# Performance work log

Measured on AMD Instinct MI355X. Metric: run time of the kernel, lower is better.

## Reference

```python
import math
import jax
import jax.numpy as jnp
from jax import lax


D_MODEL = 1024
BATCH = 16
SEQ = 256
DEPTH = 2
DEC_BATCH = 2
DEC_SEQ = 1024

GRID_W = 64
D_MIX = D_MODEL
CHUNK = 128
N_DIR = 2
EPS = 1e-6
SSD_INNER = D_MIX // 2
SSD_HEAD_DIM = 64
SSD_HEADS = SSD_INNER // SSD_HEAD_DIM
SSD_GROUPS = 2
SSD_STATE = 128
SSD_CONV = 5
SSD_CONV_DIM = SSD_INNER + 2 * SSD_GROUPS * SSD_STATE
SGU_DIM = D_MIX // 4
SGU_HEADS = 4
SGU_HEAD_DIM = SGU_DIM // SGU_HEADS
S5_DIM = D_MIX // 4
S5_GROUP_CH = 16
S5_GROUPS = S5_DIM // S5_GROUP_CH
S5_STATE = 64
D_FF = 4 * D_MODEL
OFF_Z = 0
OFF_XBC = OFF_Z + SSD_INNER
OFF_DT = OFF_XBC + SSD_CONV_DIM
OFF_SGU = OFF_DT + N_DIR * SSD_HEADS
OFF_S5 = OFF_SGU + 2 * SGU_DIM
IN_DIM = OFF_S5 + S5_DIM


def rmsnorm(x, g):
    xf = x.astype(jnp.float32)
    y = xf * lax.rsqrt(jnp.mean(xf * xf, axis=-1, keepdims=True) + EPS)
    return (y * g.astype(jnp.float32)).astype(x.dtype)


def centred_depthwise_conv(x, w, b):
    pad = (SSD_CONV - 1) // 2
    y = lax.conv_general_dilated(x, w[:, None, :], window_strides=(1,), padding=[(pad, pad)],
                                 dimension_numbers=('NWC', 'WIO', 'NWC'),
                                 feature_group_count=x.shape[-1])
    return y + b


def ssd_scan(x, dt, a, bm, cm, h0):
    b_, L, H, P = x.shape
    nc = L // CHUNK
    R = H // SSD_GROUPS
    x = x.reshape(b_, nc, CHUNK, SSD_GROUPS, R, P)
    dt = dt.reshape(b_, nc, CHUNK, SSD_GROUPS, R)
    bm = bm.reshape(b_, nc, CHUNK, SSD_GROUPS, SSD_STATE)
    cm = cm.reshape(b_, nc, CHUNK, SSD_GROUPS, SSD_STATE)
    a_cum = jnp.cumsum(dt * a.reshape(SSD_GROUPS, R), axis=2)
    xdt = x * dt[..., None]
    seg = a_cum[:, :, :, None] - a_cum[:, :, None, :]
    lower = jnp.tril(jnp.ones((CHUNK, CHUNK), dtype=bool))[:, :, None, None]
    lmat = jnp.exp(jnp.where(lower, seg, -jnp.inf))
    cb = jnp.einsum('bcqgn,bckgn->bcqkg', cm, bm)
    y_diag = jnp.einsum('bcqkg,bcqkgr,bckgrp->bcqgrp', cb, lmat, xdt)
    decay_to_end = jnp.exp(a_cum[:, :, -1:] - a_cum)
    chunk_states = jnp.einsum('bckgn,bckgr,bckgrp->bcgrpn', bm, decay_to_end, xdt)
    chunk_decay = jnp.exp(a_cum[:, :, -1])

    def step(h, inp):
        dec, st = inp
        return dec[..., None, None] * h + st, h

    h_final, h_prev = lax.scan(step, h0.reshape(b_, SSD_GROUPS, R, P, SSD_STATE),
                               (jnp.moveaxis(chunk_decay, 1, 0), jnp.moveaxis(chunk_states, 1, 0)))
    h_prev = jnp.moveaxis(h_prev, 0, 1)
    y_off = jnp.einsum('bcqgn,bcgrpn,bcqgr->bcqgrp', cm, h_prev, jnp.exp(a_cum))
    y = (y_diag + y_off).reshape(b_, L, H, P)
    return y, h_final.reshape(b_, H, P, SSD_STATE)


def ssd_mixer(s, p, h0):
    dtype = s.dtype
    b_, L, _ = s.shape
    f32 = jnp.float32
    z = s[..., OFF_Z:OFF_XBC]
    xbc = jax.nn.silu(centred_depthwise_conv(s[..., OFF_XBC:OFF_DT], p['ssd_conv_w'], p['ssd_conv_b'])).astype(f32)
    gn = SSD_GROUPS * SSD_STATE
    xs = xbc[..., :SSD_INNER].reshape(b_, L, SSD_HEADS, SSD_HEAD_DIM)
    bm = xbc[..., SSD_INNER:SSD_INNER + gn].reshape(b_, L, SSD_GROUPS, SSD_STATE)
    cm = xbc[..., SSD_INNER + gn:].reshape(b_, L, SSD_GROUPS, SSD_STATE)
    dt = jax.nn.softplus(s[..., OFF_DT:OFF_SGU].astype(f32).reshape(b_, L, N_DIR, SSD_HEADS)
                         + p['ssd_dt_bias'].astype(f32))
    a = -jnp.exp(p['ssd_a_log'].astype(f32))
    flip = lambda t: jnp.flip(t, axis=1)
    y_f, h_f = ssd_scan(xs, dt[:, :, 0], a[0], bm, cm, h0[:, 0])
    y_b, h_b = ssd_scan(flip(xs), flip(dt[:, :, 1]), a[1], flip(bm), flip(cm), h0[:, 1])
    y = y_f + flip(y_b) + p['ssd_d'].astype(f32)[:, None] * xs
    y = y.reshape(b_, L, SSD_INNER) * jax.nn.silu(z.astype(f32))
    y = rmsnorm(y, p['ssd_norm_g']).astype(dtype)
    return y, jnp.stack([h_f, h_b], axis=1)


def sgu_mixer(uv, p):
    uv = jax.nn.gelu(uv)
    u, v = uv[..., :SGU_DIM], uv[..., SGU_DIM:]
    v = rmsnorm(v, p['sgu_norm_g'])
    b_, L, _ = v.shape
    v = v.reshape(b_, L // CHUNK, CHUNK, SGU_HEADS, SGU_HEAD_DIM)
    mix = (jnp.einsum('hqk,bckhd->bcqhd', p['sgu_w'], v)
           + jnp.swapaxes(p['sgu_b'], 0, 1)[None, None, :, :, None])
    return u * mix.reshape(b_, L, SGU_DIM)


def to_col_major(u):
    b_, L, C = u.shape
    rows = L // GRID_W
    return u.reshape(b_, rows, GRID_W, C).transpose(0, 2, 1, 3).reshape(b_, L, C)


def from_col_major(u):
    b_, L, C = u.shape
    rows = L // GRID_W
    return u.reshape(b_, GRID_W, rows, C).transpose(0, 2, 1, 3).reshape(b_, L, C)


def s5_scan(bu, lam_bar, h0):
    a = jnp.broadcast_to(lam_bar, bu.shape)

    def combine(left, right):
        a_l, b_l = left
        a_r, b_r = right
        return a_r * a_l, a_r * b_l + b_r

    a_cum, b_cum = lax.associative_scan(combine, (a, bu), axis=1)
    h = a_cum * h0[:, None] + b_cum
    return h, h[:, -1]


def s5_mixer(u, p, h0, column_major):
    dtype = u.dtype
    f32 = jnp.float32
    if column_major:
        u = to_col_major(u)
    b_, L, _ = u.shape
    uf = u.astype(f32).reshape(b_, L, S5_GROUPS, S5_GROUP_CH)
    b_mat = lax.complex(p['s5_b_re'].astype(f32), p['s5_b_im'].astype(f32))
    c_mat = lax.complex(p['s5_c_re'].astype(f32), p['s5_c_im'].astype(f32))
    h_sum = 0.0
    finals = []
    for d in range(N_DIR):
        lam = lax.complex(p['s5_lambda_re'][d].astype(f32), p['s5_lambda_im'][d].astype(f32))
        step = jnp.exp(p['s5_log_dt'][d].astype(f32))[:, None]
        lam_bar = jnp.exp(lam * step)
        b_bar = ((lam_bar - 1.0) / lam)[..., None] * b_mat
        u_d = uf if d == 0 else jnp.flip(uf, axis=1)
        bu = jnp.einsum('gsc,blgc->blgs', b_bar, u_d.astype(jnp.complex64))
        h, h_last = s5_scan(bu, lam_bar, h0[:, d])
        h_sum = h_sum + (h if d == 0 else jnp.flip(h, axis=1))
        finals.append(h_last)
    y = jnp.real(jnp.einsum('gcs,blgs->blgc', c_mat, h_sum))
    y = y + p['s5_d'].astype(f32).reshape(S5_GROUPS, S5_GROUP_CH) * uf
    y = jax.nn.gelu(y.reshape(b_, L, S5_DIM))
    y = y * jax.nn.sigmoid(y @ p['s5_glu_w'].astype(f32) + p['s5_glu_b'].astype(f32))
    y = y.astype(dtype)
    if column_major:
        y = from_col_major(y)
    return y, jnp.stack(finals, axis=1)


def trunk_layer(x, mod, p, h0_ssd, h0_s5, latent):
    shift1, scale1, gate1, shift2, scale2, gate2 = jnp.split(mod, 6, axis=-1)
    h = rmsnorm(x, p['norm1_g']) * (1 + scale1) + shift1
    proj = h @ p['w_in']
    y_ssd, hs_ssd = ssd_mixer(proj[..., :OFF_SGU], p, h0_ssd)
    y_sgu = sgu_mixer(proj[..., OFF_SGU:OFF_S5], p)
    y_s5, hs_s5 = s5_mixer(proj[..., OFF_S5:], p, h0_s5, latent)
    mixed = jnp.concatenate([y_ssd, y_sgu, y_s5], axis=-1)
    x = x + gate1 * (mixed @ p['w_out'])
    h = rmsnorm(x, p['norm2_g']) * (1 + scale2) + shift2
    x = x + gate2 * (jnp.square(jax.nn.relu(h @ p['ffn_w1'])) @ p['ffn_w2'])
    return x, hs_ssd, hs_s5


def setup_inputs(seed: int = 0) -> dict:
    key = jax.random.key(seed)
    ks = iter(jax.random.split(key, 48))
    f32 = jnp.float32

    def nrm(shape, scale):
        return scale * jax.random.normal(next(ks), shape, f32)

    lo, hi = math.log(1e-3), math.log(1e-1)
    x_prompt = nrm((BATCH, SEQ, D_MODEL), 1.0)
    x_sample = nrm((DEC_BATCH, DEC_SEQ, D_MODEL), 1.0)
    state_ssd = nrm((DEC_BATCH, DEPTH, N_DIR, SSD_HEADS, SSD_HEAD_DIM, SSD_STATE), 0.5)
    state_s5_re = nrm((DEC_BATCH, DEPTH, N_DIR, S5_GROUPS, S5_STATE), 0.5)
    state_s5_im = nrm((DEC_BATCH, DEPTH, N_DIR, S5_GROUPS, S5_STATE), 0.5)
    c = nrm((DEC_BATCH, D_MODEL), 1.0)
    c_ctx = nrm((D_MODEL,), 1.0)
    ada_w = nrm((DEPTH, D_MODEL, 6 * D_MODEL), 0.3 * D_MODEL ** -0.5)
    ada_b = nrm((DEPTH, 6 * D_MODEL), 0.01)
    norm1_g = 1.0 + nrm((DEPTH, D_MODEL), 0.01)
    norm2_g = 1.0 + nrm((DEPTH, D_MODEL), 0.01)
    w_in = nrm((DEPTH, D_MODEL, IN_DIM), D_MODEL ** -0.5)
    ssd_conv_w = nrm((DEPTH, SSD_CONV, SSD_CONV_DIM), SSD_CONV ** -0.5)
    ssd_conv_b = nrm((DEPTH, SSD_CONV_DIM), 0.01)
    dt0 = jnp.exp(jax.random.uniform(next(ks), (DEPTH, N_DIR, SSD_HEADS), f32, lo, hi))
    ssd_dt_bias = dt0 + jnp.log(-jnp.expm1(-dt0))
    ssd_a_log = jnp.log(jax.random.uniform(next(ks), (DEPTH, N_DIR, SSD_HEADS), f32, 1.0, 16.0))
    ssd_d = 1.0 + nrm((DEPTH, SSD_HEADS), 0.01)
    ssd_norm_g = 1.0 + nrm((DEPTH, SSD_INNER), 0.01)
    sgu_norm_g = 1.0 + nrm((DEPTH, SGU_DIM), 0.01)
    sgu_w = nrm((DEPTH, SGU_HEADS, CHUNK, CHUNK), CHUNK ** -0.5)
    sgu_b = 1.0 + nrm((DEPTH, SGU_HEADS, CHUNK), 0.01)
    s5_lambda_re = -0.5 + nrm((DEPTH, N_DIR, S5_GROUPS, S5_STATE), 0.01)
    s5_lambda_im = math.pi * jnp.arange(S5_STATE, dtype=f32) + nrm((DEPTH, N_DIR, S5_GROUPS, S5_STATE), 0.01)
    s5_log_dt = jax.random.uniform(next(ks), (DEPTH, N_DIR, S5_GROUPS), f32, lo, hi)
    s5_b_re = nrm((DEPTH, S5_GROUPS, S5_STATE, S5_GROUP_CH), (2 * S5_GROUP_CH) ** -0.5)
    s5_b_im = nrm((DEPTH, S5_GROUPS, S5_STATE, S5_GROUP_CH), (2 * S5_GROUP_CH) ** -0.5)
    s5_c_re = nrm((DEPTH, S5_GROUPS, S5_GROUP_CH, S5_STATE), (2 * S5_STATE) ** -0.5)
    s5_c_im = nrm((DEPTH, S5_GROUPS, S5_GROUP_CH, S5_STATE), (2 * S5_STATE) ** -0.5)
    s5_d = nrm((DEPTH, S5_DIM), 1.0)
    s5_glu_w = nrm((DEPTH, S5_DIM, S5_DIM), S5_DIM ** -0.5)
    s5_glu_b = nrm((DEPTH, S5_DIM), 0.01)
    w_out = nrm((DEPTH, D_MIX, D_MODEL), D_MIX ** -0.5)
    ffn_w1 = nrm((DEPTH, D_MODEL, D_FF), D_MODEL ** -0.5)
# ... rest of the reference not shown
```

## Files before the change

kernel.hip:

```cpp
#include <hip/hip_runtime.h>
#include <hip/hip_cooperative_groups.h>
#include <cstdio>
namespace cg = cooperative_groups;

#define DUP 0
#ifndef COOP
#define COOP 1
#endif

typedef unsigned short u16;
typedef __attribute__((ext_vector_type(8))) short bf16x8;
typedef __attribute__((ext_vector_type(4))) float f32x4;
typedef __attribute__((ext_vector_type(4))) unsigned int u32x4;
typedef __attribute__((ext_vector_type(2))) unsigned int u32x2;

constexpr int T_TOK = 6144;
constexpr int DM = 1024;
constexpr int IN_DIM = 2320;
constexpr int IN_PAD = 2432;
constexpr int DFF = 4096;
constexpr int SMEM_BYTES = 143360;

constexpr size_t OFF_WIN_T = 0;
constexpr size_t OFF_WOUT_T = OFF_WIN_T + (size_t)2 * IN_PAD * 1024 * 2;
// ... 106 lines not shown

__device__ __forceinline__ void transpose_tile(const float* src, int K, int N, u16* dst, int k0, int n0, char* smem) {
  float* tile = (float*)smem;
  const int tid = otid();
#pragma unroll
  for (int i = 0; i < 4; ++i) {
    int k = (tid >> 4) + 32 * i, n4 = tid & 15;
    int n = n0 + n4 * 4;
    f32x4 v = {0.f, 0.f, 0.f, 0.f};
    if (n < N) v = *(const f32x4*)(src + (size_t)(k0 + k) * N + n);
    float* d = tile + k * 65 + n4 * 4;
    d[0] = v[0]; d[1] = v[1]; d[2] = v[2]; d[3] = v[3];
  }
  __syncthreads();
#pragma unroll
  for (int i = 0; i < 2; ++i) {
    int slot = tid + i * 512;
    int n = slot >> 4, kg = slot & 15;
    u32x4 o;
#pragma unroll
    for (int j = 0; j < 4; ++j)
      o[j] = pack2(tile[(kg * 8 + 2 * j) * 65 + n], tile[(kg * 8 + 2 * j + 1) * 65 + n]);
    *(u32x4*)(dst + (size_t)(n0 + n) * K + k0 + kg * 8) = o;
  }
  __syncthreads();
}

struct TrDesc { const float* src; u16* dst; int K, N, k0, n0; };
__device__ __forceinline__ TrDesc tr_decode(const P& p, int it) {
  TrDesc d;
  int l = it / 1464, r = it % 1464, nt;
  if (r < 304) { d.src = p.in[I_WIN] + (size_t)l * 1024 * IN_DIM; d.dst = (u16*)(p.ws + OFF_WIN_T) + (size_t)l * IN_PAD * 1024; d.K = 1024; d.N = IN_DIM; nt = 38; }
  else if (r < 432) { r -= 304; d.src = p.in[I_WOUT] + (size_t)l * 1024 * 1024; d.dst = (u16*)(p.ws + OFF_WOUT_T) + (size_t)l * 1024 * 1024; d.K = 1024; d.N = 1024; nt = 16; }
  else if (r < 944) { r -= 432; d.src = p.in[I_W1] + (size_t)l * 1024 * 4096; d.dst = (u16*)(p.ws + OFF_W1_T) + (size_t)l * 4096 * 1024; d.K = 1024; d.N = 4096; nt = 64; }
  else if (r < 1456) { r -= 944; d.src = p.in[I_W2] + (size_t)l * 4096 * 1024; d.dst = (u16*)(p.ws + OFF_W2_T) + (size_t)l * 1024 * 4096; d.K = 4096; d.N = 1024; nt = 16; }
  else { r -= 1456; d.src = p.in[I_GLUW] + (size_t)l * 256 * 256; d.dst = (u16*)(p.ws + OFF_GLU_T) + (size_t)l * 256 * 256; d.K = 256; d.N = 256; nt = 4; }
  d.k0 = (r / nt) * 128; d.n0 = (r % nt) * 64;
  return d;
}
__device__ __forceinline__ void tr_load(const TrDesc& d, int tid, f32x4 (&v)[4]) {
#pragma unroll
  for (int i = 0; i < 4; ++i) {
    const int k = (tid >> 4) + 32 * i, n = d.n0 + (tid & 15) * 4;
    v[i] = (f32x4){0.f, 0.f, 0.f, 0.f};
    if (n < d.N) v[i] = *(const f32x4*)(d.src + (size_t)(d.k0 + k) * d.N + n);
  }
}
__device__ __forceinline__ void p0_transposes(const P& p, char* smem) {
  float* tile = (float*)smem;
  const int tid = otid(), nb = gridDim.x;
  int cur = obid();
  if (cur >= 2928) return;
  f32x4 v[4];
  TrDesc d = tr_decode(p, cur);
  tr_load(d, tid, v);
  while (cur < 2928) {
    __syncthreads();
#pragma unroll
    for (int i = 0; i < 4; ++i) {
      float* q = tile + ((tid >> 4) + 32 * i) * 65 + (tid & 15) * 4;
      q[0] = v[i][0]; q[1] = v[i][1]; q[2] = v[i][2]; q[3] = v[i][3];
    }
    __syncthreads();
    const int nxt = cur + nb;
    TrDesc dn = d;
    if (nxt < 2928) { dn = tr_decode(p, nxt); tr_load(dn, tid, v); }
#pragma unroll
    for (int i = 0; i < 2; ++i) {
      const int slot = tid + i * 512;
      const int n = slot >> 4, kg = slot & 15;
      u32x4 o;
#pragma unroll
      for (int j = 0; j < 4; ++j) o[j] = pack2(tile[(kg * 8 + 2 * j) * 65 + n], tile[(kg * 8 + 2 * j + 1) * 65 + n]);
      *(u32x4*)(d.dst + (size_t)(d.n0 + n) * d.K + d.k0 + kg * 8) = o;
    }
    d = dn; cur = nxt;
  }
  __syncthreads();
}
__device__ __forceinline__ void p0_sgu_item(const P& p, int it) {
  const float* src = p.in[I_SGUW] + (size_t)it * 8192;
  u16* dst = (u16*)(p.ws + OFF_SGUW) + (size_t)it * 8192;
  const int tid = otid();
#pragma unroll
  for (int i = 0; i < 2; ++i) {
    int e = (tid + i * 512) * 8;
    f32x4 a = *(const f32x4*)(src + e), b = *(const f32x4*)(src + e + 4);
    u32x4 o = {pack2(a[0], a[1]), pack2(a[2], a[3]), pack2(b[0], b[1]), pack2(b[2], b[3])};
    *(u32x4*)(dst + e) = o;
  }
}

__device__ __forceinline__ float shx(float v, int o, int lane) {
  return __int_as_float(__builtin_amdgcn_ds_bpermute((lane ^ o) << 2, __float_as_int(v)));
}
__device__ __forceinline__ float wave_sum(float v, int lane) {
#pragma unroll
  for (int o = 32; o > 0; o >>= 1) v += shx(v, o, lane);
  return v;
}

__device__ __forceinline__ void norm_phase(const P& p, int l, int mode, const float* xa, const float* xb) {
  const int tid = otid(), w = tid >> 6, lane = tid & 63;
  const float* mod = (const float*)(p.ws + OFF_MOD);
  u16* H = (u16*)(p.ws + OFF_H);
  const float* g = mode == 0 ? p.in[I_N1G] + l * 1024 : mode == 1 ? p.in[I_N2G] + l * 1024 : p.in[I_FNG];
  for (int row = obid() * 8 + w; row < T_TOK; row += gridDim.x * 8) {
    const float* x = row < 4096 ? xa + (size_t)row * 1024 : xb + (size_t)(row - 4096) * 1024;
    f32x4 v[4];
    float ss = 0.f;
#pragma unroll
    for (int i = 0; i < 4; ++i) {
      v[i] = *(const f32x4*)(x + i * 256 + lane * 4);
#pragma unroll
      for (int j = 0; j < 4; ++j) ss += v[i][j] * v[i][j];
    }
    ss = wave_sum(ss, lane);
    float rinv = rsqrtf(ss * (1.f / 1024.f) + 1e-6f);
    int m = row < 4096 ? 0 : 1 + ((row - 4096) >> 10);
    const float* mb = mod + (size_t)(l * 3 + m) * 6144 + (mode == 1 ? 3072 : 0);
#pragma unroll
    for (int i = 0; i < 4; ++i) {
      int c = i * 256 + lane * 4;
      f32x4 gg = *(const f32x4*)(g + c);
      if (mode == 2) {
        f32x4 o;
#pragma unroll
        for (int j = 0; j < 4; ++j) o[j] = v[i][j] * rinv * gg[j];
        *(f32x4*)(p.out + (size_t)row * 1024 + c) = o;
      } else {
        f32x4 sh = *(const f32x4*)(mb + c);
        f32x4 sc = *(const f32x4*)(mb + 1024 + c);
        float o[4];
#pragma unroll
        for (int j = 0; j < 4; ++j) o[j] = v[i][j] * rinv * gg[j] * (1.f + sc[j]) + sh[j];
        u32x2 pk = {pack2(o[0], o[1]), pack2(o[2], o[3])};
        *(u32x2*)(H + (size_t)row * 1024 + c) = pk;
      }
    }
  }
}

struct Epi {
  float* outf;
  u16* outb;
  const float* xa;
  const float* xb;
  const float* gate;
  const u16* y1;
  const float* bias;
};

template <int EPI, int K>
__device__ __forceinline__ void gemm_phase(const u16* A, const u16* Bt, int ntn, const Epi& e, char* smem) {
  constexpr int LS = 72;
  constexpr int nk = K >> 6;
  u16* sA = (u16*)smem;
  u16* sB = sA + 2 * 192 * LS;
  const int tid = otid(), w = tid >> 6, lane = tid & 63, quad = lane >> 4, l15 = lane & 15;
  const int wm = w >> 1, wn = w & 1;
  const int lrow = tid >> 3, lkc = tid & 7;
  const int ntiles = 32 * ntn;
  const int bid = obid(), nb = gridDim.x;
  if (bid >= ntiles) return;
  const int total = ((ntiles - bid + nb - 1) / nb) * nk;
  u32x4 ra0[3], rb0[2], ra1[3], rb1[2];
  f32x4 acc[3][4];
#pragma unroll
  for (int i = 0; i < 3; ++i)
#pragma unroll
    for (int j = 0; j < 4; ++j) acc[i][j] = (f32x4){0.f, 0.f, 0.f, 0.f};
  auto issue = [&](u32x4 (&ra)[3], u32x4 (&rb)[2], int pos) {
    const int t = bid + (pos / nk) * nb, ks = pos % nk;
    const u16* ap = A + (size_t)((t & 31) * 192 + lrow) * K + lkc * 8 + ks * 64;
    const u16* bp = Bt + (size_t)((t >> 5) * 128 + lrow) * K + lkc * 8 + ks * 64;
#pragma unroll
    for (int i = 0; i < 3; ++i) ra[i] = *(const u32x4*)(ap + (size_t)i * 64 * K);
#pragma unroll
    for (int i = 0; i < 2; ++i) rb[i] = *(const u32x4*)(bp + (size_t)i * 64 * K);
  };
  auto stash = [&](u32x4 (&ra)[3], u32x4 (&rb)[2], int buf) {
#pragma unroll
    for (int i = 0; i < 3; ++i) *(u32x4*)(sA + buf * 192 * LS + (lrow + i * 64) * LS + lkc * 8) = ra[i];
#pragma unroll
    for (int i = 0; i < 2; ++i) *(u32x4*)(sB + buf * 128 * LS + (lrow + i * 64) * LS + lkc * 8) = rb[i];
  };
  auto body = [&](u32x4 (&ra)[3], u32x4 (&rb)[2], int pos) {
    if (pos + 1 < total) stash(ra, rb, (pos + 1) & 1);
    if (pos + 3 < total) issue(ra, rb, pos + 3);
    const int buf = pos & 1;
    const u16* cA = sA + buf * 192 * LS + (wm * 48 + l15) * LS + quad * 8;
    const u16* cB = sB + buf * 128 * LS + (wn * 64 + l15) * LS + quad * 8;
    {
      bf16x8 af[2][3], bq[2][4];
#pragma unroll
      for (int kk = 0; kk < 2; ++kk) {
#pragma unroll
        for (int i = 0; i < 3; ++i) af[kk][i] = ld_frag(cA + i * 16 * LS + kk * 32);
#pragma unroll
        for (int j = 0; j < 4; ++j) bq[kk][j] = ld_frag(cB + j * 16 * LS + kk * 32);
      }
      __builtin_amdgcn_s_setprio(1);
#pragma unroll
      for (int kk = 0; kk < 2; ++kk)
#pragma unroll
        for (int j = 0; j < 4; ++j)
#pragma unroll
          for (int i = 0; i < 3; ++i) acc[i][j] = mfma16(af[kk][i], bq[kk][j], acc[i][j]);
      __builtin_amdgcn_s_setprio(0);
    }
    if ((pos % nk) == nk - 1) {
      const int t = bid + (pos / nk) * nb;
      const int m0 = (t & 31) * 192, n0 = (t >> 5) * 128;
#pragma unroll
      for (int i = 0; i < 3; ++i)
#pragma unroll
        for (int j = 0; j < 4; ++j) {
#pragma unroll
          for (int r = 0; r < 4; ++r) {
            const int row = m0 + wm * 48 + i * 16 + quad * 4 + r;
            const int col = n0 + wn * 64 + j * 16 + l15;
            const float a = acc[i][j][r];
            if (EPI == 0) {
              if (col < IN_DIM) e.outf[(size_t)row * IN_DIM + col] = a;
            } else if (EPI == 1) {
              const float x = row < 4096 ? e.xa[(size_t)row * 1024 + col] : e.xb[(size_t)(row - 4096) * 1024 + col];
              const int m = row < 4096 ? 0 : 1 + ((row - 4096) >> 10);
              e.outf[(size_t)row * 1024 + col] = x + e.gate[m * 6144 + col] * a;
            } else if (EPI == 2) {
              const float rl = a > 0.f ? a : 0.f;
              e.outb[(size_t)row * DFF + col] = f2bf(rl * rl);
            } else {
              const float g = sigmoid_f(a + e.bias[col]);
              const float y = bf2f(e.y1[(size_t)row * 256 + col]);
              e.outb[(size_t)row * 1024 + 768 + col] = f2bf(y * g);
            }
          }
          acc[i][j] = (f32x4){0.f, 0.f, 0.f, 0.f};
        }
    }
    __syncthreads();
  };
  issue(ra0, rb0, 0);
  if (1 < total) issue(ra1, rb1, 1);
  stash(ra0, rb0, 0);
  if (2 < total) issue(ra0, rb0, 2);
  __syncthreads();
  for (int pos = 0; pos < total; pos += 2) {
    body(ra1, rb1, pos);
    if (pos + 1 < total) body(ra0, rb0, pos + 1);
  }
}

__device__ __forceinline__ void prep_conv(const P& p, int l, int ck, int s, char* smem) {
  float* tile = (float*)smem;
  const int tid = otid();
  const int row0 = ck * 128;
  int seq_lo, seq_hi;
  if (ck < 32) { seq_lo = (ck >> 1) * 256; seq_hi = seq_lo + 256; }
  else { seq_lo = 4096 + ((ck - 32) >> 3) * 1024; seq_hi = seq_lo + 1024; }
  const float* proj = (const float*)(p.ws + OFF_PROJ);
  const int c0 = s * 64;
  for (int id = tid; id < 132 * 16; id += 512) {
    int r = id >> 4, c4 = id & 15;
    int row = row0 - 2 + r;
    f32x4 v = {0.f, 0.f, 0.f, 0.f};
    if (row >= seq_lo && row < seq_hi) v = *(const f32x4*)(proj + (size_t)row * IN_DIM + 512 + c0 + c4 * 4);
    float* d = tile + r * 65 + c4 * 4;
    d[0] = v[0]; d[1] = v[1]; d[2] = v[2]; d[3] = v[3];
  }
  __syncthreads();
  const float* cw = p.in[I_CONVW] + (size_t)l * 5 * 1024;
  const float* cb = p.in[I_CONVB] + (size_t)l * 1024;
  if (s < 12) {
    u16* dstbase;
    if (s < 8) dstbase = (u16*)(p.ws + OFF_XST) + (size_t)(ck * 8 + s) * 64 * 128;
    else dstbase = (u16*)(p.ws + OFF_BMT) + ((size_t)(ck * 2 + ((s - 8) >> 1)) * 128 + ((s - 8) & 1) * 64) * 128;
#pragma unroll
    for (int it = 0; it < 2; ++it) {
      int slot = tid + it * 512;
      int pl = slot & 63, ig = slot >> 6;
      int c = c0 + pl;
      float w0 = cw[c], w1 = cw[1024 + c], w2 = cw[2048 + c], w3 = cw[3072 + c], w4 = cw[4096 + c], bb = cb[c];
      float o[8];
#pragma unroll
      for (int j = 0; j < 8; ++j) {
        int i = ig * 8 + j;
        float a = bb + tile[i * 65 + pl] * w0 + tile[(i + 1) * 65 + pl] * w1 + tile[(i + 2) * 65 + pl] * w2 +
                  tile[(i + 3) * 65 + pl] * w3 + tile[(i + 4) * 65 + pl] * w4;
        o[j] = silu_f(a);
      }
      u32x4 pk = {pack2(o[0], o[1]), pack2(o[2], o[3]), pack2(o[4], o[5]), pack2(o[6], o[7])};
      *(u32x4*)(dstbase + (size_t)pl * 128 + ig * 8) = pk;
    }
  }
  if (s >= 8) {
    u16* dstbase = s < 12 ? (u16*)(p.ws + OFF_BM) + (s - 8) * 64 : (u16*)(p.ws + OFF_CM) + (s - 12) * 64;
#pragma unroll
    for (int it = 0; it < 2; ++it) {
      int slot = tid + it * 512;
      int cg8 = slot & 7, i = slot >> 3;
      float o[8];
#pragma unroll
      for (int j = 0; j < 8; ++j) {
        int pl = cg8 * 8 + j;
        int c = c0 + pl;
        float a = cb[c] + tile[i * 65 + pl] * cw[c] + tile[(i + 1) * 65 + pl] * cw[1024 + c] +
                  tile[(i + 2) * 65 + pl] * cw[2048 + c] + tile[(i + 3) * 65 + pl] * cw[3072 + c] +
                  tile[(i + 4) * 65 + pl] * cw[4096 + c];
        o[j] = silu_f(a);
      }
      u32x4 pk = {pack2(o[0], o[1]), pack2(o[2], o[3]), pack2(o[4], o[5]), pack2(o[6], o[7])};
      *(u32x4*)(dstbase + (size_t)(row0 + i) * 256 + cg8 * 8) = pk;
    }
  }
  __syncthreads();
// ... 466 lines not shown
    for (int ns = 0; ns < 4; ++ns) {
      const bf16x8 hf = ld_frag(HPf + (size_t)pt * 16 * 128 + ns * 32 + quad * 8);
      const bf16x8 hb = ld_frag(HPb + (size_t)pt * 16 * 128 + ns * 32 + quad * 8);
      aF[0] = mfma16(cmf[0][ns], hf, aF[0]);
      aF[1] = mfma16(cmf[1][ns], hf, aF[1]);
      aB[0] = mfma16(cmf[0][ns], hb, aB[0]);
      aB[1] = mfma16(cmf[1][ns], hb, aB[1]);
    }
#pragma unroll
    for (int t = 0; t < 2; ++t)
#pragma unroll
      for (int r = 0; r < 4; ++r) {
        const int qq = q0 + t * 16 + quad * 4 + r;
        float yv = aY[t][r] + __expf(CF[qq]) * aF[t][r] + __expf(CB[qq]) * aB[t][r];
        const float zv = proj[(row0 + qq) * IN_DIM + h * 64 + pt * 16 + l15];
        yv *= silu_f(zv);
        ybuf[(t * 16 + r) * 65 + pt * 16] = yv;
        ss[t][r] += yv * yv;
      }
  }
  const int lane2 = otid() & 63;
#pragma unroll
  for (int t = 0; t < 2; ++t)
#pragma unroll
    for (int r = 0; r < 4; ++r) {
      float sv = ss[t][r];
#pragma unroll
      for (int o = 1; o < 16; o <<= 1) sv += shx(sv, o, lane2);
      ss[t][r] = sv;
    }
  if (l15 == 0) {
#pragma unroll
    for (int t = 0; t < 2; ++t)
#pragma unroll
      for (int r = 0; r < 4; ++r) red[(t * 16 + quad * 4 + r) * 8 + h] = ss[t][r];
  }
  __syncthreads();
  u16* MIX = (u16*)(p.ws + OFF_MIXED);
  const float* ng = p.in[I_SSDNG] + l * 512 + h * 64;
#pragma unroll
  for (int t = 0; t < 2; ++t)
#pragma unroll
    for (int r = 0; r < 4; ++r) {
      const int qq = q0 + t * 16 + quad * 4 + r;
      float tot = 0.f;
#pragma unroll
      for (int hh = 0; hh < 8; ++hh) tot += red[(t * 16 + quad * 4 + r) * 8 + hh];
      const float rinv = rsqrtf(tot * (1.f / 512.f) + 1e-6f);
#pragma unroll
      for (int pt = 0; pt < 4; ++pt) {
        const int pc = pt * 16 + l15;
        MIX[(row0 + qq) * 1024 + h * 64 + pc] = f2bf(ybuf[(t * 16 + r) * 65 + pt * 16] * rinv * ng[pc]);
      }
    }
  __syncthreads();
}

#define XB_TMO      128
#define XB_XCNT(j)  (256  + 64 * (j))
#define XB_XSUB(j)  (1280 + 64 * (j))
#define XB_XGEN(j)  (2304 + 64 * (j))
#define XB_TOP      3328
#define XB_TOPGEN   3392
#define XCD_BAR_WORDS 3456
#define XB_SPIN_CAP (1u << 18)
#define LAS __attribute__((address_space(3)))
__device__ __forceinline__ unsigned xb_ld(unsigned* p) { return __hip_atomic_load(p, __ATOMIC_RELAXED, __HIP_MEMORY_SCOPE_AGENT); }
__device__ __forceinline__ unsigned xb_add(unsigned* p, unsigned v) { return __hip_atomic_fetch_add(p, v, __ATOMIC_RELAXED, __HIP_MEMORY_SCOPE_AGENT); }
__device__ __forceinline__ unsigned xb_xcc_id() { return (unsigned)__builtin_amdgcn_s_getreg((3 << 11) | 20) & 0xFu; }
#define XB_SPIN(cond, bar) do { unsigned _sp = 0; while (cond) { __builtin_amdgcn_s_sleep(1); \
    if ((++_sp & 255u) == 0u) { if (xb_ld(&(bar)[XB_TMO])) break; if (_sp > XB_SPIN_CAP) { atomicAdd(&(bar)[XB_TMO], 1u); break; } } } } while (0)
struct XcdBarrier { unsigned* bar; unsigned x; volatile LAS unsigned* st; };
__device__ __forceinline__ XcdBarrier xcd_barrier_post(unsigned* bar, volatile LAS unsigned* st) {
  XcdBarrier b; b.bar = bar; b.x = xb_xcc_id(); b.st = st;
  if (threadIdx.x == 0) (void)xb_add(&bar[XB_XCNT(b.x)], 1u);
  return b;
}
__device__ __forceinline__ void xcd_barrier_complete(unsigned* bar, unsigned x, unsigned& nloc, unsigned& nx) {
  const unsigned G = gridDim.x * gridDim.y * gridDim.z;
  unsigned sum, cnt, mine, sp = 0u;
  for (;;) {
    sum = 0u; cnt = 0u; mine = 0u;
#pragma unroll
    for (unsigned j = 0; j < 16; ++j) { const unsigned c = xb_ld(&bar[XB_XCNT(j)]); sum += c; cnt += (c > 0u) ? 1u : 0u; mine = (j == x) ? c : mine; }
    if (sum == G) break;
    __builtin_amdgcn_s_sleep(1);
    if ((++sp & 255u) == 0u) { if (xb_ld(&bar[XB_TMO])) break; if (sp > XB_SPIN_CAP) { atomicAdd(&bar[XB_TMO], 1u); break; } }
  }
  nloc = mine > 0u ? mine : 1u; nx = cnt > 0u ? cnt : 1u;
}
__device__ __forceinline__ void xcd_barrier(const XcdBarrier& b) {
  asm volatile("s_waitcnt vmcnt(0)" ::: "memory");
  __syncthreads();
  if (threadIdx.x == 0) {
    unsigned* bar = b.bar;
    __builtin_amdgcn_s_waitcnt(0);
    unsigned nloc = b.st[0], nx = b.st[1];
    if (nloc == 0u) { xcd_barrier_complete(bar, b.x, nloc, nx); b.st[0] = nloc; b.st[1] = nx; }
    const unsigned old = xb_add(&bar[XB_XSUB(b.x)], 1u);
    const unsigned gen = old / nloc;
    if (old + 1u == (gen + 1u) * nloc) {
      __builtin_amdgcn_fence(__ATOMIC_RELEASE, "agent");
      asm volatile("s_waitcnt vmcnt(0)" ::: "memory");
      const unsigned og = xb_add(&bar[XB_TOP], 1u);
      const unsigned tg = og / nx;
      if (og + 1u == (tg + 1u) * nx) xb_add(&bar[XB_TOPGEN], 1u);
      else XB_SPIN(xb_ld(&bar[XB_TOPGEN]) == tg, bar);
      __builtin_amdgcn_fence(__ATOMIC_ACQUIRE, "agent");
      xb_add(&bar[XB_XGEN(b.x)], 1u);
      asm volatile("s_waitcnt vmcnt(0)" ::: "memory");
    } else {
      XB_SPIN(xb_ld(&bar[XB_XGEN(b.x)]) == gen, bar);
      __builtin_amdgcn_fence(__ATOMIC_ACQUIRE, "agent");
      asm volatile("s_waitcnt vmcnt(0)" ::: "memory");
    }
  }
  __syncthreads();
}

__device__ __forceinline__ int next_item(unsigned* ctr, int* slot) {
  __syncthreads();
  if (threadIdx.x == 0) *slot = (int)xb_add(ctr, 1u);
  __syncthreads();
  return *slot;
}

__device__ __forceinline__ void run_phase(const P& p, int ph, int rep, char* smem, int* qslot) {
  const int nb = gridDim.x, bid = obid();
  unsigned* qctr = (unsigned*)(p.ws + OFF_BAR) + 3520 + 16 * (ph * 2 + rep);
  if (ph == 0) {
    for (int it = bid; it < 96 + 16 + 1; it += nb) {
      if (it < 96) mod_item(p, it, smem);
      else if (it < 112) p0_sgu_item(p, it - 96);
      else s5_table_item(p);
    }
    p0_transposes(p, smem);
    return;
  }
  if (ph == 21) {
    norm_phase(p, 0, 2, (const float*)(p.ws + OFF_XB), (const float*)(p.ws + OFF_XB) + (size_t)4096 * 1024);
    return;
  }
  const int l = (ph - 1) / 10, sp = (ph - 1) % 10;
  const float* x0a = l == 0 ? p.in[I_XP] : (const float*)(p.ws + OFF_XB);
  const float* x0b = l == 0 ? p.in[I_XS] : (const float*)(p.ws + OFF_XB) + (size_t)4096 * 1024;
  const float* x1a = (const float*)(p.ws + OFF_XA);
  const float* x1b = x1a + (size_t)4096 * 1024;
  const float* mod = (const float*)(p.ws + OFF_MOD) + (size_t)l * 3 * 6144;
  Epi e{};
  switch (sp) {
    case 0: norm_phase(p, l, 0, x0a, x0b); break;
    case 1:
      e.outf = (float*)(p.ws + OFF_PROJ);
      gemm_phase<0, 1024>((const u16*)(p.ws + OFF_H), (const u16*)(p.ws + OFF_WIN_T) + (size_t)l * IN_PAD * 1024, 19, e, smem);
      break;
    case 2:
      for (int it = next_item(qctr, qslot); it < 48 * 18; it = next_item(qctr, qslot)) {
        if (it < 48) prep_v(p, l, it, smem);
        else if (it < 48 + 768) { int k = it - 48; prep_conv(p, l, k >> 4, k & 15, smem); }
        else prep_dt(p, l, it - 816, smem);
      }
      break;
    case 3: {
      constexpr int NA = 384 * ((DUP & 8) ? 2 : 1), NB = 768 * ((DUP & 16) ? 2 : 1);
      for (int it = next_item(qctr, qslot); it < NA + NB; it = next_item(qctr, qslot)) {
        if (it < NA) ssd_state_item(p, l, it % 384);
        else s5_local_item(p, l, (it - NA) % 768, smem);
      }
    } break;
    case 4: {
      constexpr int NA = 192 * ((DUP & 1) ? 2 : 1), NB = 768 * ((DUP & 2) ? 2 : 1), NC = 192 * ((DUP & 4) ? 2 : 1);
      for (int it = next_item(qctr, qslot); it < NA + NB + NC; it = next_item(qctr, qslot)) {
        if (it < NA) ssd_out_item(p, l, it % 192, smem);
        else if (it < NA + NB) s5_out_item(p, l, (it - NA) % 768, smem);
        else sgu_item(p, l, (it - NA - NB) % 192);
      }
    } break;
    case 5:
      e.outb = (u16*)(p.ws + OFF_MIXED);
      e.y1 = (const u16*)(p.ws + OFF_Y1B);
      e.bias = p.in[I_GLUB] + l * 256;
      gemm_phase<3, 256>((const u16*)(p.ws + OFF_Y1B), (const u16*)(p.ws + OFF_GLU_T) + (size_t)l * 256 * 256, 2, e, smem);
      break;
    case 6:
      e.outf = (float*)(p.ws + OFF_XA);
      e.xa = x0a; e.xb = x0b; e.gate = mod + 2048;
      gemm_phase<1, 1024>((const u16*)(p.ws + OFF_MIXED), (const u16*)(p.ws + OFF_WOUT_T) + (size_t)l * 1024 * 1024, 8, e, smem);
      break;
    case 7: norm_phase(p, l, 1, x1a, x1b); break;
    case 8:
      e.outb = (u16*)(p.ws + OFF_PROJ);
      gemm_phase<2, 1024>((const u16*)(p.ws + OFF_H), (const u16*)(p.ws + OFF_W1_T) + (size_t)l * 4096 * 1024, 32, e, smem);
      break;
    case 9:
      e.outf = (float*)(p.ws + OFF_XB);
      e.xa = x1a; e.xb = x1b; e.gate = mod + 5120;
      gemm_phase<1, 4096>((const u16*)(p.ws + OFF_PROJ), (const u16*)(p.ws + OFF_W2_T) + (size_t)l * 1024 * 4096, 8, e, smem);
      break;
  }
}

#ifndef REP_MASK
#define REP_MASK 0
#endif
__device__ __forceinline__ int phase_type(int ph) { return ph == 0 ? 10 : ph == 21 ? 11 : (ph - 1) % 10; }

__global__ void __launch_bounds__(512) mega(P p, int ph_lo, int ph_hi, int coop) {
  __shared__ __attribute__((aligned(16))) char smem[SMEM_BYTES];
  __shared__ __attribute__((aligned(16))) unsigned xb_words[4];
  XcdBarrier xb;
  if (coop) {
    if (threadIdx.x < 4) xb_words[threadIdx.x] = 0u;
    __syncthreads();
    xb = xcd_barrier_post((unsigned*)(p.ws + OFF_BAR), (volatile LAS unsigned*)xb_words);
  }
  for (int ph = ph_lo; ph < ph_hi; ++ph) {
    const int reps = ((REP_MASK >> phase_type(ph)) & 1) ? 2 : 1;
    for (int r = 0; r < reps; ++r) run_phase(p, ph, r, smem, (int*)&xb_words[2]);
    if (coop == 1 && ph + 1 < ph_hi) xcd_barrier(xb);
    if (coop == 2) cg::this_grid().sync();
  }
}

extern "C" void kernel_launch(void* const* d_in, const int* in_sizes, int n_in, void* d_out, int out_size, void* d_ws,
                              size_t ws_size, hipStream_t stream) {
  static int grid_blocks = 0;
  if (!grid_blocks) {
    int dev = 0, cus = 0, per_cu = 0;
    hipGetDevice(&dev);
    hipDeviceGetAttribute(&cus, hipDeviceAttributeMultiprocessorCount, dev);
    hipOccupancyMaxActiveBlocksPerMultiprocessor(&per_cu, mega, 512, 0);
    if (per_cu < 1) per_cu = 1;
    grid_blocks = cus * per_cu;
  }
  P p{};
  for (int i = 0; i < 35; ++i) p.in[i] = (const float*)d_in[i];
  p.out = (float*)d_out;
  p.ws = (char*)d_ws;
  if (ws_size < WS_TOTAL) { fprintf(stderr, "workspace too small: %zu < %zu\n", ws_size, (size_t)WS_TOTAL); return; }
#if COOP
  hipMemsetAsync((char*)d_ws + OFF_BAR, 0, 65536, stream);
  int lo = 0, hi = 22, coop = 1;
  void* args[] = {&p, &lo, &hi, &coop};
  hipError_t err = hipLaunchCooperativeKernel((void*)mega, dim3(grid_blocks), dim3(512), args, 0, stream);
  if (err != hipSuccess) fprintf(stderr, "cooperative launch failed: %s (grid %d)\n", hipGetErrorString(err), grid_blocks);
#else
  for (int ph = 0; ph < 22; ++ph) mega<<<dim3(grid_blocks), dim3(512), 0, stream>>>(p, ph, ph + 1, 0);
#endif
}
```

Before: 1.240 ms.

## Rebalance mixer phases and overlap GLU GEMM with SSD output to drop a barrier

Mixer work items are redistributed across the persistent-kernel phases. S5 local scans move into the prep phase, and S5 output plus SGU items move into the SSD-state phase. The GLU GEMM now runs on the last 64 blocks concurrently with the SSD output items, so its separate phase and one grid-wide barrier per layer are skipped. gemm_phase takes explicit block id and count so it can run on a subset of the grid. The trade-off is possible load imbalance, since the GEMM subset and the dynamic queue compete within the same phase.

```diff
diff --git a/kernel.hip b/kernel.hip
--- a/kernel.hip
+++ b/kernel.hip
@@ -282,7 +282,7 @@
 };
 
 template <int EPI, int K>
-__device__ __forceinline__ void gemm_phase(const u16* A, const u16* Bt, int ntn, const Epi& e, char* smem) {
+__device__ __forceinline__ void gemm_phase(const u16* A, const u16* Bt, int ntn, const Epi& e, char* smem, int bid, int nb) {
   constexpr int LS = 72;
   constexpr int nk = K >> 6;
   u16* sA = (u16*)smem;
@@ -291,7 +291,6 @@
   const int wm = w >> 1, wn = w & 1;
   const int lrow = tid >> 3, lkc = tid & 7;
   const int ntiles = 32 * ntn;
-  const int bid = obid(), nb = gridDim.x;
   if (bid >= ntiles) return;
   const int total = ((ntiles - bid + nb - 1) / nb) * nk;
   u32x4 ra0[3], rb0[2], ra1[3], rb1[2];
@@ -1064,50 +1063,52 @@
     case 0: norm_phase(p, l, 0, x0a, x0b); break;
     case 1:
       e.outf = (float*)(p.ws + OFF_PROJ);
-      gemm_phase<0, 1024>((const u16*)(p.ws + OFF_H), (const u16*)(p.ws + OFF_WIN_T) + (size_t)l * IN_PAD * 1024, 19, e, smem);
+      gemm_phase<0, 1024>((const u16*)(p.ws + OFF_H), (const u16*)(p.ws + OFF_WIN_T) + (size_t)l * IN_PAD * 1024, 19, e, smem, bid, nb);
       break;
-    case 2:
-      for (int it = next_item(qctr, qslot); it < 48 * 18; it = next_item(qctr, qslot)) {
+    case 2: {
+      constexpr int NB = 768 * ((DUP & 16) ? 2 : 1);
+      for (int it = next_item(qctr, qslot); it < 864 + NB; it = next_item(qctr, qslot)) {
         if (it < 48) prep_v(p, l, it, smem);
-        else if (it < 48 + 768) { int k = it - 48; prep_conv(p, l, k >> 4, k & 15, smem); }
-        else prep_dt(p, l, it - 816, smem);
-      }
-      break;
+        else if (it < 48 + NB) s5_local_item(p, l, (it - 48) % 768, smem);
+        else if (it < 48 + NB + 768) { int k = it - 48 - NB; prep_conv(p, l, k >> 4, k & 15, smem); }
+        else prep_dt(p, l, it - 816 - NB, smem);
+      }
+    } break;
     case 3: {
-      constexpr int NA = 384 * ((DUP & 8) ? 2 : 1), NB = 768 * ((DUP & 16) ? 2 : 1);
-      for (int it = next_item(qctr, qslot); it < NA + NB; it = next_item(qctr, qslot)) {
+      constexpr int NA = 384 * ((DUP & 8) ? 2 : 1), NB = 768 * ((DUP & 2) ? 2 : 1), NC = 192 * ((DUP & 4) ? 2 : 1);
+      for (int it = next_item(qctr, qslot); it < NA + NB + NC; it = next_item(qctr, qslot)) {
         if (it < NA) ssd_state_item(p, l, it % 384);
-        else s5_local_item(p, l, (it - NA) % 768, smem);
+        else if (it < NA + NB) s5_out_item(p, l, (it - NA) % 768, smem);
+        else sgu_item(p, l, (it - NA - NB) % 192);
       }
     } break;
     case 4: {
-      constexpr int NA = 192 * ((DUP & 1) ? 2 : 1), NB = 768 * ((DUP & 2) ? 2 : 1), NC = 192 * ((DUP & 4) ? 2 : 1);
-      for (int it = next_item(qctr, qslot); it < NA + NB + NC; it = next_item(qctr, qslot)) {
-        if (it < NA) ssd_out_item(p, l, it % 192, smem);
-        else if (it < NA + NB) s5_out_item(p, l, (it - NA) % 768, smem);
-        else sgu_item(p, l, (it - NA - NB) % 192);
-      }
+      constexpr int NA = 192 * ((DUP & 1) ? 2 : 1);
+      Epi ge{};
+      ge.outb = (u16*)(p.ws + OFF_MIXED);
+      ge.y1 = (const u16*)(p.ws + OFF_Y1B);
+      ge.bias = p.in[I_GLUB] + l * 256;
+      {
+        const int g0 = nb > 64 ? nb - 64 : 0;
+        if (bid >= g0) gemm_phase<3, 256>((const u16*)(p.ws + OFF_Y1B), (const u16*)(p.ws + OFF_GLU_T) + (size_t)l * 256 * 256, 2, ge, smem, bid - g0, nb - g0);
+      }
+      for (int it = next_item(qctr, qslot); it < NA; it = next_item(qctr, qslot)) ssd_out_item(p, l, it % 192, smem);
     } break;
-    case 5:
-      e.outb = (u16*)(p.ws + OFF_MIXED);
-      e.y1 = (const u16*)(p.ws + OFF_Y1B);
-      e.bias = p.in[I_GLUB] + l * 256;
-      gemm_phase<3, 256>((const u16*)(p.ws + OFF_Y1B), (const u16*)(p.ws + OFF_GLU_T) + (size_t)l * 256 * 256, 2, e, smem);
-      break;
+    case 5: break;
     case 6:
       e.outf = (float*)(p.ws + OFF_XA);
       e.xa = x0a; e.xb = x0b; e.gate = mod + 2048;
-      gemm_phase<1, 1024>((const u16*)(p.ws + OFF_MIXED), (const u16*)(p.ws + OFF_WOUT_T) + (size_t)l * 1024 * 1024, 8, e, smem);
+      gemm_phase<1, 1024>((const u16*)(p.ws + OFF_MIXED), (const u16*)(p.ws + OFF_WOUT_T) + (size_t)l * 1024 * 1024, 8, e, smem, bid, nb);
       break;
     case 7: norm_phase(p, l, 1, x1a, x1b); break;
     case 8:
       e.outb = (u16*)(p.ws + OFF_PROJ);
-      gemm_phase<2, 1024>((const u16*)(p.ws + OFF_H), (const u16*)(p.ws + OFF_W1_T) + (size_t)l * 4096 * 1024, 32, e, smem);
+      gemm_phase<2, 1024>((const u16*)(p.ws + OFF_H), (const u16*)(p.ws + OFF_W1_T) + (size_t)l * 4096 * 1024, 32, e, smem, bid, nb);
       break;
     case 9:
       e.outf = (float*)(p.ws + OFF_XB);
       e.xa = x1a; e.xb = x1b; e.gate = mod + 5120;
-      gemm_phase<1, 4096>((const u16*)(p.ws + OFF_PROJ), (const u16*)(p.ws + OFF_W2_T) + (size_t)l * 1024 * 4096, 8, e, smem);
+      gemm_phase<1, 4096>((const u16*)(p.ws + OFF_PROJ), (const u16*)(p.ws + OFF_W2_T) + (size_t)l * 1024 * 4096, 8, e, smem, bid, nb);
       break;
   }
 }
@@ -1127,6 +1128,7 @@
     xb = xcd_barrier_post((unsigned*)(p.ws + OFF_BAR), (volatile LAS unsigned*)xb_words);
   }
   for (int ph = ph_lo; ph < ph_hi; ++ph) {
+    if (phase_type(ph) == 5) continue;
     const int reps = ((REP_MASK >> phase_type(ph)) & 1) ? 2 : 1;
     for (int r = 0; r < reps; ++r) run_phase(p, ph, r, smem, (int*)&xb_words[2]);
     if (coop == 1 && ph + 1 < ph_hi) xcd_barrier(xb);
```

Result: faster. 1.205 ms (-2.8%).
